# Performance work log

Measured on AMD Instinct MI355X. Metric: run time of the kernel, lower is better.

Reference implementation:

```python
import math
import jax
import jax.numpy as jnp
from jax import lax
import numpy as np

D_MODEL = 1024
BATCH = 16
SEQ = 4096
DEPTH = 2

CTX_LEN = 256
GRID_W = 64

SWA_HEADS = 4
SWA_KV_HEADS = 2
SWA_HEAD_DIM = 64
SWA_WINDOW = 128
SWA_BLOCK = 128
DN_HEADS = 4
DN_HEAD_DIM = 64
DN_CONV = 5
DN_CHUNK = 64
RET_HEADS = 4
RET_QK_DIM = 32
RET_V_DIM = 64
RET_CHUNK = 64
MLA_HEADS = 4
MLA_Q_RANK = 256
MLA_KV_RANK = 128
MLA_NOPE_DIM = 64
MLA_ROPE_DIM = 32
MLA_V_DIM = 64
MLA_BLOCK = 128

D_FF = 4 * D_MODEL
ROPE_BASE = 10000.0
NORM_EPS = 1e-6
LN_EPS = 1e-5
DEEPNORM_ALPHA = (2 * DEPTH) ** 0.25
DEEPNORM_BETA = (8 * DEPTH) ** -0.25

SWA_Q = SWA_HEADS * SWA_HEAD_DIM
SWA_KV = SWA_KV_HEADS * SWA_HEAD_DIM
DN_W = DN_HEADS * DN_HEAD_DIM
RET_QK = RET_HEADS * RET_QK_DIM
RET_V = RET_HEADS * RET_V_DIM
MLA_OUT = MLA_HEADS * MLA_V_DIM
MIX_WIDTH = SWA_Q + DN_W + RET_V + MLA_OUT
IN_SPLITS = (SWA_Q, SWA_KV, SWA_KV, 3 * DN_W, DN_W, 4 * DN_HEADS, RET_QK, RET_QK, RET_V, RET_V,
             MLA_Q_RANK, MLA_KV_RANK, MLA_ROPE_DIM)
IN_WIDTH = sum(IN_SPLITS)


F32 = jnp.float32


def layer_norm(x, g, b):
    xf = x.astype(F32)
    mu = jnp.mean(xf, axis=-1, keepdims=True)
    var = jnp.mean(jnp.square(xf - mu), axis=-1, keepdims=True)
    return ((xf - mu) * lax.rsqrt(var + LN_EPS) * g.astype(F32) + b.astype(F32)).astype(x.dtype)


def rms_norm(x, g):
    xf = x.astype(F32)
    return (xf * lax.rsqrt(jnp.mean(xf * xf, axis=-1, keepdims=True) + NORM_EPS) * g.astype(F32)).astype(x.dtype)


def head_layer_norm(o, g):
    b_, t_, h_, d_ = o.shape
    mu = jnp.mean(o, axis=-1, keepdims=True)
    var = jnp.mean(jnp.square(o - mu), axis=-1, keepdims=True)
    return ((o - mu) * lax.rsqrt(var + NORM_EPS)).reshape(b_, t_, h_ * d_) * g.astype(F32)


def l2norm(t):
    return t * lax.rsqrt(jnp.sum(t * t, axis=-1, keepdims=True) + NORM_EPS)


def rope_freqs(dim):
    return ROPE_BASE ** (-jnp.arange(0, dim, 2, dtype=F32) / dim)


def axial_rope(rows, rot_dim):
    row = jnp.broadcast_to(jnp.arange(rows, dtype=F32)[:, None], (rows, GRID_W)).reshape(-1)
    col = jnp.broadcast_to(jnp.arange(GRID_W, dtype=F32)[None, :], (rows, GRID_W)).reshape(-1)
    inv = rope_freqs(rot_dim // 2)
    ang = jnp.concatenate([row[:, None] * inv, col[:, None] * inv], axis=-1)
    return jnp.cos(ang), jnp.sin(ang)


def sequence_rope(n_tok, rot_dim):
    ang = jnp.arange(n_tok, dtype=F32)[:, None] * rope_freqs(rot_dim)
    return jnp.cos(ang), jnp.sin(ang)


def apply_rope(x, cos, sin):
    xf = x.astype(F32)
    x1, x2 = jnp.split(xf, 2, axis=-1)
    c = cos[:, None, :]
    s = sin[:, None, :]
    return jnp.concatenate([x1 * c - x2 * s, x1 * s + x2 * c], axis=-1).astype(x.dtype)


def _flip_t(t):
    return jnp.flip(t, axis=2)


def _split_columns(z):
    idx = np.cumsum(np.array(IN_SPLITS))[:-1].tolist()
    return jnp.split(z, idx, axis=-1)


def short_conv(x, w):
    k_width, ch = w.shape
    pad = k_width // 2
    return lax.conv_general_dilated(x, w[:, None, :].astype(x.dtype), window_strides=(1,),
                                    padding=[(pad, pad)], dimension_numbers=('NWC', 'WIO', 'NWC'),
                                    feature_group_count=ch)


def swa_group(q, k, v, qc, kc, vc, sink, cos, sin, with_ctx_out):
    b_, s_, _ = q.shape
    l_ = kc.shape[1]
    grp = SWA_HEADS // SWA_KV_HEADS
    w_ = SWA_BLOCK
    nb = s_ // w_
    d = SWA_HEAD_DIM
    scale = d ** -0.5
    q = apply_rope(q.reshape(b_, s_, SWA_HEADS, d), cos, sin).reshape(b_, nb, w_, SWA_KV_HEADS, grp, d)
    k = apply_rope(k.reshape(b_, s_, SWA_KV_HEADS, d), cos, sin)
    v = v.reshape(b_, s_, SWA_KV_HEADS, d)
    kc = kc.reshape(b_, l_, SWA_KV_HEADS, d)
    vc = vc.reshape(b_, l_, SWA_KV_HEADS, d)

    def band(t):
        tp = jnp.pad(t, ((0, 0), (w_, w_), (0, 0), (0, 0))).reshape(b_, nb + 2, w_, SWA_KV_HEADS, d)
        return jnp.concatenate([tp[:, :-2], tp[:, 1:-1], tp[:, 2:]], axis=2)

    kb, vb = band(k), band(v)
    qpos = jnp.arange(s_).reshape(nb, w_)
    kpos = (jnp.arange(nb) * w_ - w_)[:, None] + jnp.arange(3 * w_)[None, :]
    rel = kpos[:, None, :] - qpos[:, :, None]
    valid = (jnp.abs(rel) <= SWA_WINDOW) & (kpos >= 0)[:, None, :] & (kpos < s_)[:, None, :]
    sink_hg = sink.astype(F32).reshape(SWA_KV_HEADS, grp)
    s_loc = jnp.where(valid, jnp.einsum('bnqhgd,bnkhd->bhgnqk', q, kb).astype(F32) * scale, -jnp.inf)
    s_ctx = jnp.einsum('bnqhgd,bkhd->bhgnqk', q, kc).astype(F32) * scale
    s_sink = jnp.broadcast_to(sink_hg[None, :, :, None, None, None], s_ctx.shape[:-1] + (1,))
    p = jax.nn.softmax(jnp.concatenate([s_loc, s_ctx, s_sink], axis=-1), axis=-1).astype(v.dtype)
    y = (jnp.einsum('bhgnqk,bnkhd->bnqhgd', p[..., :3 * w_], vb)
         + jnp.einsum('bhgnqk,bkhd->bnqhgd', p[..., 3 * w_:3 * w_ + l_], vc)).reshape(b_, s_, SWA_Q)
    yc = None
    if with_ctx_out:
        qcg = qc.reshape(b_, l_, SWA_KV_HEADS, grp, d)
        sc = jnp.einsum('bqhgd,bkhd->bhgqk', qcg, kc).astype(F32) * scale
        ss = jnp.broadcast_to(sink_hg[None, :, :, None, None], sc.shape[:-1] + (1,))
        pc = jax.nn.softmax(jnp.concatenate([sc, ss], axis=-1), axis=-1).astype(vc.dtype)
        yc = jnp.einsum('bhgqk,bkhd->bqhgd', pc[..., :l_], vc).reshape(b_, l_, SWA_Q)
    return y, yc


def _delta_update(s, w_i, u_i, kt_i, gl_i):
    v_new = u_i - jnp.einsum('bhcd,bhde->bhce', w_i, s)
    s_new = s * jnp.exp(gl_i)[..., None, None] + jnp.einsum('bhcd,bhce->bhde', kt_i, v_new)
    return s_new, v_new


def gated_delta_chunked(q, k, v, log_g, beta, state0):
    b_, h_, t_, dk = k.shape
    dv = v.shape[-1]
    c_ = DN_CHUNK
    n = t_ // c_
    k = k.reshape(b_, h_, n, c_, dk)
    v = v.reshape(b_, h_, n, c_, dv)
    g_cum = jnp.cumsum(log_g.reshape(b_, h_, n, c_), axis=-1)
    beta = beta.reshape(b_, h_, n, c_, 1)
    incl = jnp.tril(jnp.ones((c_, c_), bool))
    strict = jnp.tril(jnp.ones((c_, c_), bool), -1)
    decay = jnp.exp(jnp.where(incl, g_cum[..., :, None] - g_cum[..., None, :], -jnp.inf))
    kb = k * beta
    a_mat = jnp.where(strict, jnp.einsum('bhncd,bhnsd->bhncs', kb, k) * decay, 0.0)
    lhs = a_mat + jnp.eye(c_, dtype=a_mat.dtype)
    rhs = jnp.concatenate([kb * jnp.exp(g_cum)[..., None], v * beta], axis=-1)
    wu = lax.linalg.triangular_solve(lhs, rhs, left_side=True, lower=True)
    w, u = wu[..., :dk], wu[..., dk:]
    g_last = g_cum[..., -1]
    k_tail = k * jnp.exp(g_last[..., None] - g_cum)[..., None]
    chunks = lambda t: jnp.moveaxis(t, 2, 0)
    if q is None:
        def step_state(s, inp):
            s_new, _ = _delta_update(s, *inp)
            return s_new, None
        s_last, _ = lax.scan(step_state, state0, (chunks(w), chunks(u), chunks(k_tail), chunks(g_last)))
        return None, s_last
    q = q.reshape(b_, h_, n, c_, dk)
    qk = jnp.einsum('bhncd,bhnsd->bhncs', q, k) * decay
    q_dec = q * jnp.exp(g_cum)[..., None]

    def step(s, inp):
        w_i, u_i, kt_i, gl_i, qd_i, qk_i = inp
        s_new, v_new = _delta_update(s, w_i, u_i, kt_i, gl_i)
        o_i = jnp.einsum('bhcd,bhde->bhce', qd_i, s) + jnp.einsum('bhcs,bhse->bhce', qk_i, v_new)
        return s_new, o_i

    s_last, o = lax.scan(step, state0, (chunks(w), chunks(u), chunks(k_tail), chunks(g_last),
                                        chunks(q_dec), chunks(qk)))
    return jnp.moveaxis(o, 0, 2).reshape(b_, h_, t_, dv), s_last


def deltanet_group(qkv, z, ab, qkv_c, z_c, ab_c, conv_w, a_log, dt_bias, norm_g, with_ctx_out):
    def prep(qkv_, ab_):
        b_, t_, _ = qkv_.shape
        y = jax.nn.silu(short_conv(qkv_, conv_w)).astype(F32)
        q, k, v = [t.reshape(b_, t_, DN_HEADS, DN_HEAD_DIM).transpose(0, 2, 1, 3) for t in jnp.split(y, 3, axis=-1)]
        q = l2norm(q) * DN_HEAD_DIM ** -0.5
        k = l2norm(k)
        ab_ = ab_.astype(F32).reshape(b_, t_, 2, 2, DN_HEADS)
        log_g = -jnp.exp(a_log.astype(F32)) * jax.nn.softplus(ab_[:, :, :, 0] + dt_bias.astype(F32))
        beta = jax.nn.sigmoid(ab_[:, :, :, 1])
        return q, k, v, log_g.transpose(2, 0, 3, 1), beta.transpose(2, 0, 3, 1)

    def out(o, z_):
        b_, t_, _ = z_.shape
        o = rms_norm(o.transpose(0, 2, 1, 3), norm_g) * jax.nn.silu(z_.astype(F32)).reshape(b_, t_, DN_HEADS, DN_HEAD_DIM)
        return o.reshape(b_, t_, DN_W).astype(z_.dtype)

    qc, kc, vc, lgc, bc = prep(qkv_c, ab_c)
    q, k, v, lg, bt = prep(qkv, ab)
    zero = jnp.zeros((qkv.shape[0], DN_HEADS, DN_HEAD_DIM, DN_HEAD_DIM), F32)
    oc_f, s_f = gated_delta_chunked(qc if with_ctx_out else None, kc, vc, lgc[0], bc[0], zero)
    oc_b, s_b = gated_delta_chunked(_flip_t(qc) if with_ctx_out else None, _flip_t(kc), _flip_t(vc),
                                    _flip_t(lgc[1]), _flip_t(bc[1]), zero)
    o_f, _ = gated_delta_chunked(q, k, v, lg[0], bt[0], s_f)
    o_b, _ = gated_delta_chunked(_flip_t(q), _flip_t(k), _flip_t(v), _flip_t(lg[1]), _flip_t(bt[1]), s_b)
    y = out(o_f + _flip_t(o_b), z)
    yc = out(oc_f + _flip_t(oc_b), z_c) if with_ctx_out else None
    return y, yc

# ... rest of the reference not shown
```

## Files before the change

### kernel.hip

```cpp
#include <hip/hip_runtime.h>
#include <hip/hip_cooperative_groups.h>
#include <cstdio>
namespace cg = cooperative_groups;

#define DI __device__ __forceinline__
typedef unsigned short u16;
typedef unsigned int u32;
using bf16x8 = __attribute__((ext_vector_type(8))) short;
using s16x4 = __attribute__((ext_vector_type(4))) short;
using f32x16 = __attribute__((ext_vector_type(16))) float;
typedef __bf16 bfv2 __attribute__((ext_vector_type(2)));
typedef float flv2 __attribute__((ext_vector_type(2)));
#define MFMA(a, b, c) __builtin_amdgcn_mfma_f32_32x32x16_bf16((a), (b), (c), 0, 0, 0)
#define VHALF ((int)__builtin_amdgcn_readfirstlane((int)(threadIdx.x >> 8)))
#define VTID ((int)(threadIdx.x & 255))
#define VB ((int)(blockIdx.x * 2 + VHALF))
#define VG ((int)(gridDim.x * 2))

constexpr int NB = 16, TT = 4096, LC = 256, DM = 1024, NLAT = NB * TT, NCTX = NB * LC, ROWS = NLAT + NCTX;
constexpr int ZW = 2816, DFF = 4096, NPOS = TT + LC;
constexpr int AP = 1152;
constexpr int WP = 1152;
constexpr int WP2 = 4224;
constexpr int HP = 4224;
// ... 172 lines not shown
#pragma unroll
        for (int j = 0; j < 2; ++j)
#pragma unroll
          for (int g = 0; g < 16; ++g) Cs[(i * 32 + crow(g, h)) * CSL + wn * 64 + j * 32 + r] = acc[i][j][g];
    }
    __syncthreads();
    epi(half);
  }
}

constexpr int CSW = 264;
template <typename Epi>
DI void gemm_tile512(const u16* __restrict__ A, int lda, const u16* __restrict__ Bt, int ldb, int K, char* lds_all, Epi epi) {
  constexpr int STG = 2 * 256 * GS;
  u16* S0 = (u16*)lds_all;
  float* Cs = (float*)lds_all;
  int tid_ = threadIdx.x;
  asm volatile("" : "+v"(tid_));
  const int tid = tid_, wave = tid >> 6, lane = tid & 63, r = lane & 31, h = lane >> 5;
  const int wm = wave >> 2, wn = wave & 3;
  f32x16 acc[4][2];
#pragma unroll
  for (int i = 0; i < 4; ++i)
#pragma unroll
    for (int j = 0; j < 2; ++j) acc[i][j] = zero16();
  const int lrow = tid >> 3, lcol = (tid & 7) * 8;
  const u16* Ap = A + (size_t)lrow * lda + lcol;
  const u16* Bp = Bt + (size_t)lrow * ldb + lcol;
  u16* Sw = S0 + lrow * GS + lcol;
  u32x4 ra[4], rb[4];
#define G5_LOAD(k0)                                                                 \
  {                                                                                 \
    _Pragma("unroll") for (int i_ = 0; i_ < 4; ++i_) ra[i_] = ldg16(Ap + (size_t)(i_ * 64) * lda + (k0)); \
    _Pragma("unroll") for (int i_ = 0; i_ < 4; ++i_) rb[i_] = ldg16(Bp + (size_t)(i_ * 64) * ldb + (k0)); \
  }
#define G5_STORE(s)                                                                 \
  {                                                                                 \
    _Pragma("unroll") for (int i_ = 0; i_ < 4; ++i_) *(u32x4*)(Sw + (s) * STG + i_ * 64 * GS) = ra[i_]; \
    _Pragma("unroll") for (int i_ = 0; i_ < 4; ++i_) *(u32x4*)(Sw + (s) * STG + 256 * GS + i_ * 64 * GS) = rb[i_]; \
  }
#define G5_COMPUTE(s)                                                                             \
  {                                                                                               \
    const u16* As_ = S0 + (s) * STG;                                                              \
    const u16* Bs_ = As_ + 256 * GS;                                                              \
    _Pragma("unroll") for (int ks = 0; ks < 4; ++ks) {                                            \
      bf16x8 fa[4], fb[2];                                                                        \
      _Pragma("unroll") for (int i_ = 0; i_ < 4; ++i_)                                            \
        fa[i_] = *(const bf16x8*)(As_ + (wm * 128 + i_ * 32 + r) * GS + ks * 16 + 8 * h);         \
      _Pragma("unroll") for (int j_ = 0; j_ < 2; ++j_)                                            \
        fb[j_] = *(const bf16x8*)(Bs_ + (wn * 64 + j_ * 32 + r) * GS + ks * 16 + 8 * h);          \
      _Pragma("unroll") for (int i_ = 0; i_ < 4; ++i_)                                            \
        _Pragma("unroll") for (int j_ = 0; j_ < 2; ++j_) acc[i_][j_] = MFMA(fa[i_], fb[j_], acc[i_][j_]); \
    }                                                                                             \
  }
  const int nk = K >> 6;
  __syncthreads();
  G5_LOAD(0);
  G5_STORE(0);
  G5_LOAD(64);
  __syncthreads();
  for (int kt = 0; kt + 2 < nk; ++kt) {
    const int cur = kt & 1;
    G5_STORE(cur ^ 1);
    G5_LOAD((kt + 2) << 6);
    G5_COMPUTE(cur);
    __syncthreads();
  }
  {
    const int cur = (nk - 2) & 1;
    G5_STORE(cur ^ 1);
    G5_COMPUTE(cur);
    __syncthreads();
    G5_COMPUTE(cur ^ 1);
  }
#pragma unroll 1
  for (int half = 0; half < 2; ++half) {
    __syncthreads();
    if (wm == half) {
#pragma unroll
      for (int i = 0; i < 4; ++i)
#pragma unroll
        for (int j = 0; j < 2; ++j)
#pragma unroll
          for (int g = 0; g < 16; ++g) Cs[(i * 32 + crow(g, h)) * CSW + wn * 64 + j * 32 + r] = acc[i][j][g];
    }
    __syncthreads();
    epi(half);
  }
}

DI void wtrans_tile(const float* __restrict__ src, int K, int N, u16* __restrict__ dst, int ldw, int tk, int tn,
                    const float* __restrict__ kscale, char* lds) {
  float* t = (float*)lds;
  int tid_ = VTID;
  asm volatile("" : "+v"(tid_));
  const int tid = tid_, j = tid & 63, i0 = tid >> 6;
  const int k0 = tk * 64, n0 = tn * 64;
  __syncthreads();
#pragma unroll
  for (int q = 0; q < 16; ++q) {
    int i = i0 + 4 * q;
    float v = (n0 + j < N) ? src[(size_t)(k0 + i) * N + n0 + j] : 0.f;
    if (kscale) v *= kscale[k0 + i];
    t[i * 65 + j] = v;
  }
  __syncthreads();
#pragma unroll 4
  for (int q = 0; q < 16; ++q) {
    int jj = i0 + 4 * q;
    dst[(size_t)(n0 + jj) * ldw + k0 + j] = f2bf(t[j * 65 + jj]);
  }
}

DI void ada_tile(const Params& p, int layer, int cg64, char* lds) {
  float* sc = (float*)lds;
  int tid_ = VTID;
  asm volatile("" : "+v"(tid_));
  const int tid = tid_;
  __syncthreads();
  for (int e = tid; e < 17 * 1024; e += 256) {
    int bi = e >> 10, k = e & 1023;
    float v = bi < 16 ? p.c[bi * 1024 + k] : p.c_ctx[k];
    sc[e] = siluf(v);
  }
  __syncthreads();
  const int col = tid & 63, kq = tid >> 6;
  const int n = cg64 * 64 + col;
  const float* w = p.ada_w + (size_t)layer * 1024 * 6144 + n;
  float acc[17];
#pragma unroll
  for (int i = 0; i < 17; ++i) acc[i] = 0.f;
#pragma unroll 8
  for (int kk = 0; kk < 256; ++kk) {
    int k = kq * 256 + kk;
    float wv = w[(size_t)k * 6144];
#pragma unroll
    for (int i = 0; i < 17; ++i) acc[i] += sc[i * 1024 + k] * wv;
  }
  __syncthreads();
  float* red = (float*)lds;
#pragma unroll
  for (int i = 0; i < 17; ++i) red[(kq * 17 + i) * 64 + col] = acc[i];
  __syncthreads();
  float* mod = (float*)(p.ws + O_MOD) + (size_t)layer * 17 * 6144;
  for (int e = tid; e < 17 * 64; e += 256) {
    int bi = e >> 6, cc = e & 63;
    float s = red[(0 * 17 + bi) * 64 + cc] + red[(1 * 17 + bi) * 64 + cc] + red[(2 * 17 + bi) * 64 + cc] +
              red[(3 * 17 + bi) * 64 + cc];
    int nn = cg64 * 64 + cc;
    mod[bi * 6144 + nn] = s + p.ada_b[layer * 6144 + nn];
  }
}

DI void phase0a(const Params& p, char* lds) {
  int tid_ = VTID;
  asm volatile("" : "+v"(tid_));
  const int tid = tid_;
  for (int t = VB; t < 6544; t += VG) {
    if (t < 6096) {
      int layer = t / 3048, q = t % 3048;
      if (q < 704) {
        wtrans_tile(p.w_in + (size_t)layer * 1024 * 2736, 1024, 2736, (u16*)(p.ws + O_WIN + layer * SZ_WIN), WP, q / 44, q % 44,
                    nullptr, lds);
      } else if (q < 960) {
        q -= 704;
        wtrans_tile(p.w_out + (size_t)layer * 1024 * 1024, 1024, 1024, (u16*)(p.ws + O_WOUT + layer * SZ_WOUT), WP, q / 16, q % 16,
                    nullptr, lds);
      } else if (q < 1984) {
        q -= 960;
        wtrans_tile(p.w_ff1 + (size_t)layer * 1024 * 4096, 1024, 4096, (u16*)(p.ws + O_WFF1 + layer * SZ_WFF), WP, q / 64, q % 64,
                    nullptr, lds);
      } else if (q < 3008) {
        q -= 1984;
        wtrans_tile(p.w_ff2 + (size_t)layer * 4096 * 1024, 4096, 1024, (u16*)(p.ws + O_WFF2 + layer * SZ_WFF), WP2, q / 16, q % 16,
                    nullptr, lds);
      } else if (q < 3032) {
        q -= 3008;
        wtrans_tile(p.mla_w_uq + (size_t)layer * 256 * 384, 256, 384, (u16*)(p.ws + O_WUQ + layer * SZ_WUQ), 256, q / 6, q % 6,
                    p.mla_q_norm + layer * 256, lds);
      } else {
        q -= 3032;
        wtrans_tile(p.mla_w_ukv + (size_t)layer * 128 * 512, 128, 512, (u16*)(p.ws + O_WUKV + layer * SZ_WUKV), 128, q / 8, q % 8,
                    p.mla_kv_norm + layer * 128, lds);
      }
    } else if (t < 6288) {
      int q = t - 6096;
      ada_tile(p, q / 96, q % 96, lds);
    } else {
      int q = t - 6288;
      float2* tab = (float2*)(p.ws + O_TAB);
      for (int e = q * 1024 + tid; e < (q + 1) * 1024; e += 256) {
        int tok = e >> 6, i = e & 63;
        float ang;
        if (i < 32) {
          int f = i & 15;
          float inv = powf(10000.f, -(float)(2 * f) / 32.f);
          ang = (float)(i < 16 ? (tok >> 6) : (tok & 63)) * inv;
        } else if (i < 48) {
          int f = i - 32;
          float inv = powf(10000.f, -(float)(2 * f) / 32.f);
          ang = (float)tok * inv;
        } else {
          int f = (i - 48) & 7;
          float inv = powf(10000.f, -(float)(2 * f) / 16.f);
          ang = (float)((i - 48) < 8 ? (tok >> 6) : (tok & 63)) * inv;
        }
        float sn, cs;
        sincosf(ang, &sn, &cs);
        tab[e] = make_float2(cs, sn);
      }
    }
  }
}

DI void modulate_rows(const Params& p, int layer_mod, int nrows) {
  int tid_ = VTID;
  asm volatile("" : "+v"(tid_));
  const int tid = tid_, wave = tid >> 6, lane = tid & 63;
  const float* mod = (const float*)(p.ws + O_MOD) + (size_t)layer_mod * 17 * 6144;
  u16* act = (u16*)(p.ws + O_ACT);
  const int stride = VG * 4;
  for (int row0 = VB * 4 + wave; row0 < nrows; row0 += 2 * stride) {
    const int row1 = row0 + stride;
    const bool has1 = row1 < nrows;
    float4 va[4], vb[4];
#pragma unroll
    for (int i = 0; i < 4; ++i) {
      va[i] = *(const float4*)(xrow0(p, row0) + (i * 64 + lane) * 4);
      vb[i] = has1 ? *(const float4*)(xrow0(p, row1) + (i * 64 + lane) * 4) : make_float4(0.f, 0.f, 0.f, 0.f);
    }
#pragma unroll
    for (int rr = 0; rr < 2; ++rr) {
      if (rr == 1 && !has1) break;
      const int row = rr ? row1 : row0;
      const float* m = mod + rowb(row) * 6144;
#pragma unroll
      for (int i = 0; i < 4; ++i) {
        int col = (i * 64 + lane) * 4;
        float4 v = rr ? vb[i] : va[i];
        float4 sh = *(const float4*)(m + col);
        float4 sc = *(const float4*)(m + 1024 + col);
        uint2 o;
        o.x = pack2(v.x * (1.f + sc.x) + sh.x, v.y * (1.f + sc.y) + sh.y);
        o.y = pack2(v.z * (1.f + sc.z) + sh.z, v.w * (1.f + sc.w) + sh.w);
        *(uint2*)(act + (size_t)row * AP + col) = o;
      }
    }
  }
}

DI void ln_rows(const Params& p, const float* g, const float* bb, int nrows, int mod_layer, int sh_chunk, bool write_act) {
  int tid_ = VTID;
  asm volatile("" : "+v"(tid_));
  const int tid = tid_, wave = tid >> 6, lane = tid & 63;
  u16* act = (u16*)(p.ws + O_ACT);
  const int stride = VG * 4;
  for (int row0 = VB * 4 + wave; row0 < nrows; row0 += 2 * stride) {
    const int row1 = row0 + stride;
    const bool has1 = row1 < nrows;
    float4 va[4], vb[4];
    float sa = 0.f, sb = 0.f;
#pragma unroll
    for (int i = 0; i < 4; ++i) {
      va[i] = *(const float4*)(xrow(p, row0) + (i * 64 + lane) * 4);
      vb[i] = has1 ? *(const float4*)(xrow(p, row1) + (i * 64 + lane) * 4) : make_float4(0.f, 0.f, 0.f, 0.f);
    }
#pragma unroll
    for (int i = 0; i < 4; ++i) {
      sa += va[i].x + va[i].y + va[i].z + va[i].w;
      sb += vb[i].x + vb[i].y + vb[i].z + vb[i].w;
    }
    const float ma = wave_sum(sa) * (1.f / 1024.f), mb = wave_sum(sb) * (1.f / 1024.f);
    float qa = 0.f, qb = 0.f;
#pragma unroll
    for (int i = 0; i < 4; ++i) {
      va[i].x -= ma; va[i].y -= ma; va[i].z -= ma; va[i].w -= ma;
      vb[i].x -= mb; vb[i].y -= mb; vb[i].z -= mb; vb[i].w -= mb;
      qa += va[i].x * va[i].x + va[i].y * va[i].y + va[i].z * va[i].z + va[i].w * va[i].w;
      qb += vb[i].x * vb[i].x + vb[i].y * vb[i].y + vb[i].z * vb[i].z + vb[i].w * vb[i].w;
    }
    const float ra = rsqrtf(wave_sum(qa) * (1.f / 1024.f) + 1e-5f), rb = rsqrtf(wave_sum(qb) * (1.f / 1024.f) + 1e-5f);
#pragma unroll
    for (int rr = 0; rr < 2; ++rr) {
      if (rr == 1 && !has1) break;
      const int row = rr ? row1 : row0;
      const float rstd = rr ? rb : ra;
      float* dst = xrow(p, row);
      if (write_act && lane == 0) ((float2*)(p.ws + O_ST))[row] = make_float2(rr ? mb : ma, rstd);
      const float* m = (const float*)(p.ws + O_MOD) + (size_t)mod_layer * 17 * 6144 + rowb(row) * 6144 + sh_chunk * 1024;
#pragma unroll
      for (int i = 0; i < 4; ++i) {
        int col = (i * 64 + lane) * 4;
        float4 v = rr ? vb[i] : va[i];
        float4 gg = *(const float4*)(g + col);
        float4 bv = *(const float4*)(bb + col);
        float4 y;
        y.x = v.x * rstd * gg.x + bv.x; y.y = v.y * rstd * gg.y + bv.y;
        y.z = v.z * rstd * gg.z + bv.z; y.w = v.w * rstd * gg.w + bv.w;
        if (!write_act) *(float4*)(dst + col) = y;
        if (write_act) {
          float4 sh = *(const float4*)(m + col);
          float4 sc = *(const float4*)(m + 1024 + col);
          uint2 o;
          o.x = pack2(y.x * (1.f + sc.x) + sh.x, y.y * (1.f + sc.y) + sh.y);
          o.y = pack2(y.z * (1.f + sc.z) + sh.z, y.w * (1.f + sc.w) + sh.w);
          *(uint2*)(act + (size_t)row * AP + col) = o;
        }
      }
    }
  }
}

DI void gemm_phase(const Params& p, int layer, int mode, int nrows, char* lds_all) {
  int tid_ = threadIdx.x;
  asm volatile("" : "+v"(tid_));
  const int tid = tid_;
  const float* Cs = (const float*)lds_all;
  int ntn, K, lda, ldb;
  const u16 *A, *Bt;
  if (mode == 0) { ntn = 11; K = 1024; lda = AP; ldb = WP; A = (const u16*)(p.ws + O_ACT); Bt = (const u16*)(p.ws + O_WIN + layer * SZ_WIN); }
  else if (mode == 1) { ntn = 4; K = 1024; lda = AP; ldb = WP; A = (const u16*)(p.ws + O_ACT); Bt = (const u16*)(p.ws + O_WOUT + layer * SZ_WOUT); }
  else if (mode == 2) { ntn = 16; K = 1024; lda = AP; ldb = WP; A = (const u16*)(p.ws + O_ACT); Bt = (const u16*)(p.ws + O_WFF1 + layer * SZ_WFF); }
  else { ntn = 4; K = 4096; lda = HP; ldb = WP2; A = (const u16*)(p.ws + O_Z); Bt = (const u16*)(p.ws + O_WFF2 + layer * SZ_WFF); }
  const int ntm = nrows >> 8;
  const float* mod = (const float*)(p.ws + O_MOD) + (size_t)layer * 17 * 6144;
  const bool swz = (gridDim.x & 7) == 0;
  const int xcd = swz ? (blockIdx.x & 7) : 0, nx = swz ? 8 : 1;
  const int jb = swz ? (blockIdx.x >> 3) : blockIdx.x, nj = swz ? (gridDim.x >> 3) : gridDim.x;
  const int per = 2 * ntn, nsr = ntm >> 1;
  for (int i = jb;; i += nj) {
    const int srl = i / per, rem = i - srl * per;
    const int sr = xcd + nx * srl;
    if (sr >= nsr) break;
    const int tn = rem >> 1, tm = sr * 2 + (rem & 1);
    const int m0 = tm * 256, n0 = tn * 256;
    gemm_tile512(A + (size_t)m0 * lda, lda, Bt + (size_t)n0 * ldb, ldb, K, lds_all, [&](int half) {
      for (int idx = tid; idx < 128 * 64; idx += 512) {
        const int rr = idx >> 6, c4 = (idx & 63) * 4;
        const int row = m0 + half * 128 + rr, col = n0 + c4;
        float4 v = *(const float4*)(Cs + rr * CSW + c4);
        if (mode == 0) {
          uint2 o;
// ... 634 lines not shown
      st_transp(R1, LS, kk, wm, wn, r, h);
      st_transp(R2, LS, T, wm, wn, r, h);
    }
    __syncthreads();
    for (int k = 1; k < 6; ++k) {
      f32x16 M = mm64t<4>(R1, LS, R2, LS, wm, wn, r, h, lane);
      st_transp(R4, LS, M, wm, wn, r, h);
      __syncthreads();
      f32x16 X = mm64t<4>(R2, LS, R4, LS, wm, wn, r, h, lane);
      {
        const int s = wn * 32 + r;
#pragma unroll
        for (int g = 0; g < 16; ++g) {
          int c = wm * 32 + crow(g, h);
          if ((c >> (k + 1)) == (s >> (k + 1)) && (c >> k) != (s >> k)) T[g] -= X[g];
        }
      }
      __syncthreads();
      st_transp(R2, LS, T, wm, wn, r, h);
      __syncthreads();
    }
    {
      const float fb0 = bt[lc], fk0 = fb0 * __expf(gc[lc]);
      const float fb1 = bt[lc + 32], fk1 = fb1 * __expf(gc[lc + 32]);
      st8s(R1 + lc * LS + lp, ck0, fk0);
      st8s(R1 + (lc + 32) * LS + lp, ck1, fk1);
      st8s(R3 + lc * LS + lp, cv0, fb0);
      st8s(R3 + (lc + 32) * LS + lp, cv1, fb1);
    }
    __syncthreads();
    f32x16 W = mm64x<4, true, true>(R2, LS, R1, LS, wm, wn, r, h, lane);
    f32x16 U = mm64x<4, true, true>(R2, LS, R3, LS, wm, wn, r, h, lane);
    st_transp(R4, LS, W, wm, wn, r, h);
    __syncthreads();
    {
      f32x16 ws = mm64t<4>(R4, LS, St, LS, wm, wn, r, h, lane);
#pragma unroll
      for (int g = 0; g < 16; ++g) U[g] -= ws[g];
      st_transp(R1, LS, U, wm, wn, r, h);
    }
    *(uint4*)(R2 + lc * LS + lp) = cq0;
    *(uint4*)(R2 + (lc + 32) * LS + lp) = cq1;
    st8s(R5 + lc * LS + lp, ck0, __expf(gl - gc[lc]));
    st8s(R5 + (lc + 32) * LS + lp, ck1, __expf(gl - gc[lc + 32]));
    __syncthreads();
    {
      f32x16 qk = mm64<4>(R2, LS, kA, LS, wm, wn, r, h);
      const int s = wn * 32 + r;
      const float gs = gc[s];
#pragma unroll
      for (int g = 0; g < 16; ++g) {
        int c = wm * 32 + crow(g, h);
        qk[g] = (s <= c) ? qk[g] * __expf(gc[c] - gs) : 0.f;
      }
      st_transp(R3, LS, qk, wm, wn, r, h);
    }
    __syncthreads();
    {
      f32x16 o1 = mm64<4>(R2, LS, St, LS, wm, wn, r, h);
      f32x16 o2 = mm64t<4>(R3, LS, R1, LS, wm, wn, r, h, lane);
      f32x16 sn = mm64x<4, true, false>(R5, LS, R1, LS, wm, wn, r, h, lane);
      const float egl = __expf(gl);
#pragma unroll
      for (int g = 0; g < 16; ++g) {
        int c = wm * 32 + crow(g, h);
        float ov = o1[g] * __expf(gc[c]) + o2[g];
        OUT[(size_t)rowof(n, c) * opitch + hh * 64 + wn * 32 + r] = f2bf(ov);
        S[g] = S[g] * egl + sn[g];
      }
    }
    __syncthreads();
    st_transp(St, LS, S, wm, wn, r, h);
  }
}

DI void ret_chain(const Params& p, int layer, int chain, char* lds) {
  int tid_ = VTID;
  asm volatile("" : "+v"(tid_));
  const int tid = tid_, wave = tid >> 6, lane = tid & 63, r = lane & 31, h = lane >> 5;
  const int wm = wave >> 1, wn = wave & 1;
  const int b = chain >> 3, hh = (chain >> 1) & 3, dir = chain & 1;
  constexpr int L4 = 40;
  u16* qA = (u16*)lds;
  u16* kA = qA + 64 * L4;
  u16* ks = kA + 64 * L4;
  u16* vs = ks + 64 * LS;
  u16* QK = vs + 64 * LS;
  u16* Rt = QK + 64 * LS;
  const u16* QC = (const u16*)(p.ws + O_QC);
  const u16* KC = (const u16*)(p.ws + O_KC);
  const u16* Z = (const u16*)(p.ws + O_Z);
  u16* OUT = dir ? (u16*)(p.ws + O_ORB) : (u16*)(p.ws + O_ACT) + 512;
  const int opitch = dir ? 256 : AP;
  const int lc = tid >> 2, lp4 = (tid & 3) * 8;
  const int vc = tid >> 3, vp = (tid & 7) * 8;
  const float lg = log1pf(-expf(p.ret_l1m[layer * 8 + dir * 4 + hh]));
  f32x16 R = zero16();
  auto rowof = [&](int n, int c) -> int {
    int cn, base, len;
    if (n < 4) { cn = n; base = NLAT + b * LC; len = LC; } else { cn = n - 4; base = b * TT; len = TT; }
    int pos = cn * 64 + c;
    return base + (dir ? len - 1 - pos : pos);
  };
  uint4 pq, pk, pv0, pv1;
#define RET_LOAD(n)                                                                                   \
  {                                                                                                   \
    const int row_ = rowof((n), lc);                                                                  \
    pq = *(const uint4*)(QC + (size_t)row_ * 128 + hh * 32 + lp4);                                    \
    pk = *(const uint4*)(KC + (size_t)row_ * 128 + hh * 32 + lp4);                                    \
    pv0 = *(const uint4*)(Z + (size_t)rowof((n), vc) * ZW + C_CV + hh * 64 + vp);                     \
    pv1 = *(const uint4*)(Z + (size_t)rowof((n), vc + 32) * ZW + C_CV + hh * 64 + vp);                \
  }
  RET_LOAD(0);
  for (int n = 0; n < 68; ++n) {
    __syncthreads();
    *(uint4*)(qA + lc * L4 + lp4) = pq;
    *(uint4*)(kA + lc * L4 + lp4) = pk;
    st8s(ks + lc * L4 + lp4, pk, __expf((float)(63 - lc) * lg));
    *(uint4*)(vs + vc * LS + vp) = pv0;
    *(uint4*)(vs + (vc + 32) * LS + vp) = pv1;
    if (wm == 0) st_transp(Rt, L4, R, wm, wn, r, h);
    if (n + 1 < 68) RET_LOAD(n + 1);
    __syncthreads();
    {
      f32x16 qk = mm64<2>(qA, L4, kA, L4, wm, wn, r, h);
      const int s = wn * 32 + r;
#pragma unroll
      for (int g = 0; g < 16; ++g) {
        int c = wm * 32 + crow(g, h);
        qk[g] = (s <= c) ? qk[g] * __expf((float)(c - s) * lg) : 0.f;
      }
      st_transp(QK, LS, qk, wm, wn, r, h);
    }
    __syncthreads();
    {
      f32x16 o1 = mm64x<4, true, true>(QK, LS, vs, LS, wm, wn, r, h, lane);
      f32x16 o2 = mm64<2>(qA, L4, Rt, L4, wm, wn, r, h);
      const float gch = __expf(64.f * lg);
#pragma unroll
      for (int g = 0; g < 16; ++g) {
        int c = wm * 32 + crow(g, h);
        float ov = o1[g] + __expf((float)(c + 1) * lg) * o2[g];
        OUT[(size_t)rowof(n, c) * opitch + hh * 64 + wn * 32 + r] = f2bf(ov);
      }
      if (wm == 0) {
        f32x16 rn = mm64x<4, true, true>(ks, L4, vs, LS, wm, wn, r, h, lane);
#pragma unroll
        for (int g = 0; g < 16; ++g) R[g] = R[g] * gch + rn[g];
      }
    }
  }
}

DI void mixer_phase(const Params& p, int layer, char* lds, char* lds_all, int* s_tile) {
  int* cnt = (int*)(p.ws + O_CNT) + layer;
  const int nattn = layer == 0 ? 2176 : 2048;
  const int total = 128 + 128 + 2 * nattn;
  for (;;) {
    __syncthreads();
    if (threadIdx.x == 0) *s_tile = atomicAdd(cnt, 1);
    __syncthreads();
    const int t = 2 * (*s_tile) + VHALF;
    if (t >= total) break;
    if (t < 128) dn_chain(p, t, lds);
    else if (t < 256) ret_chain(p, layer, t - 128, lds);
    else if (t < 256 + nattn) mla_attn(p, t - 256, lds_all);
    else swa_attn(p, layer, t - 256 - nattn, lds_all);
  }
}

DI void dn_finalize(const Params& p, int layer, int nrows) {
  int tid_ = VTID;
  asm volatile("" : "+v"(tid_));
  const int tid = tid_;
  const u16* OB = (const u16*)(p.ws + O_OB);
  const u16* Z = (const u16*)(p.ws + O_Z);
  u16* act = (u16*)(p.ws + O_ACT);
  const int ntask = nrows * 32, stride = VG * 256;
  for (int id0 = VB * 256 + tid; id0 < ntask; id0 += 4 * stride) {
    u32x4 a[4], b[4], z[4];
#pragma unroll
    for (int u = 0; u < 4; ++u) {
      const int id = id0 + u * stride;
      const bool ok = id < ntask;
      const int row = ok ? (id >> 5) : 0, c8 = id & 31;
      a[u] = ldg16(act + (size_t)row * AP + 256 + c8 * 8);
      b[u] = ldg16(OB + (size_t)row * 256 + c8 * 8);
      z[u] = ldg16(Z + (size_t)row * ZW + C_BZ + c8 * 8);
    }
#pragma unroll
    for (int u = 0; u < 4; ++u) {
      const int id = id0 + u * stride;
      const int row = id >> 5, c8 = id & 31;
      float fa[8], fb[8], fz[8], o[8];
      unpack8(a[u], fa); unpack8(b[u], fb); unpack8(z[u], fz);
      float ss = 0.f;
#pragma unroll
      for (int e = 0; e < 8; ++e) { o[e] = fa[e] + fb[e]; ss += o[e] * o[e]; }
      ss += __shfl_xor(ss, 1); ss += __shfl_xor(ss, 2); ss += __shfl_xor(ss, 4);
      const float rn = rsqrtf(ss * (1.f / 64.f) + 1e-6f);
      const float4 g0 = *(const float4*)(p.dn_norm_g + layer * 64 + (c8 & 7) * 8), g1 = *(const float4*)(p.dn_norm_g + layer * 64 + (c8 & 7) * 8 + 4);
      const float gg[8] = {g0.x, g0.y, g0.z, g0.w, g1.x, g1.y, g1.z, g1.w};
#pragma unroll
      for (int e = 0; e < 8; ++e) o[e] = o[e] * rn * gg[e] * siluf(fz[e]);
      if (id < ntask) *(u32x4*)(act + (size_t)row * AP + 256 + c8 * 8) = pack8(o);
    }
  }
  const u16* ORB = (const u16*)(p.ws + O_ORB);
  for (int id0 = VB * 256 + tid; id0 < ntask; id0 += 4 * stride) {
    u32x4 a[4], b[4], z[4];
#pragma unroll
    for (int u = 0; u < 4; ++u) {
      const int id = id0 + u * stride;
      const bool ok = id < ntask;
      const int row = ok ? (id >> 5) : 0, c8 = id & 31;
      a[u] = ldg16(act + (size_t)row * AP + 512 + c8 * 8);
      b[u] = ldg16(ORB + (size_t)row * 256 + c8 * 8);
      z[u] = ldg16(Z + (size_t)row * ZW + C_CG + c8 * 8);
    }
#pragma unroll
    for (int u = 0; u < 4; ++u) {
      const int id = id0 + u * stride;
      const int row = id >> 5, c8 = id & 31;
      float fa[8], fb[8], fz[8], o[8];
      unpack8(a[u], fa); unpack8(b[u], fb); unpack8(z[u], fz);
      float sm = 0.f;
#pragma unroll
      for (int e = 0; e < 8; ++e) { o[e] = fa[e] + fb[e]; sm += o[e]; }
      sm += __shfl_xor(sm, 1); sm += __shfl_xor(sm, 2); sm += __shfl_xor(sm, 4);
      const float mean = sm * (1.f / 64.f);
      float ss = 0.f;
#pragma unroll
      for (int e = 0; e < 8; ++e) { o[e] -= mean; ss += o[e] * o[e]; }
      ss += __shfl_xor(ss, 1); ss += __shfl_xor(ss, 2); ss += __shfl_xor(ss, 4);
      const float rn = rsqrtf(ss * (1.f / 64.f) + 1e-6f);
      const float4 g0 = *(const float4*)(p.ret_norm_g + layer * 256 + c8 * 8), g1 = *(const float4*)(p.ret_norm_g + layer * 256 + c8 * 8 + 4);
      const float gg[8] = {g0.x, g0.y, g0.z, g0.w, g1.x, g1.y, g1.z, g1.w};
#pragma unroll
      for (int e = 0; e < 8; ++e) o[e] = o[e] * rn * gg[e] * siluf(fz[e]);
      if (id < ntask) *(u32x4*)(act + (size_t)row * AP + 512 + c8 * 8) = pack8(o);
    }
  }
}

DI void gbar(const Params& p, unsigned& target) {
  unsigned* bar = (unsigned*)(p.ws + O_CNT + 128);
  target += gridDim.x;
  __syncthreads();
  if (threadIdx.x == 0) {
    __builtin_amdgcn_fence(__ATOMIC_RELEASE, "agent");
    __hip_atomic_fetch_add(bar, 1u, __ATOMIC_RELAXED, __HIP_MEMORY_SCOPE_AGENT);
    while (__hip_atomic_load(bar, __ATOMIC_RELAXED, __HIP_MEMORY_SCOPE_AGENT) < target) __builtin_amdgcn_s_sleep(2);
    __builtin_amdgcn_fence(__ATOMIC_ACQUIRE, "agent");
  }
  __syncthreads();
}

__global__ void __launch_bounds__(512, 2) fwd_megakernel(Params p) {
  __shared__ __attribute__((aligned(16))) char lds_all[2 * LDS_BYTES];
  __shared__ int s_tile;
  char* lds = lds_all + VHALF * LDS_BYTES;
  cg::grid_group grid = cg::this_grid();
  if (p.ws == nullptr) grid.sync();
  unsigned bt = 0;
  phase0a(p, lds);
  gbar(p, bt);
  modulate_rows(p, 0, ROWS);
  gbar(p, bt);
  for (int layer = 0; layer < 2; ++layer) {
    const int nrows = layer == 0 ? ROWS : NLAT;
    gemm_phase(p, layer, 0, ROWS, lds_all);
    gbar(p, bt);
    prep_phase(p, layer, lds);
    gbar(p, bt);
    mixer_phase(p, layer, lds, lds_all, &s_tile);
    gbar(p, bt);
    dn_finalize(p, layer, nrows);
    gbar(p, bt);
    gemm_phase(p, layer, 1, nrows, lds_all);
    gbar(p, bt);
    ln_rows(p, p.ln1_g + layer * DM, p.ln1_b + layer * DM, nrows, layer, 3, true);
    gbar(p, bt);
    gemm_phase(p, layer, 2, nrows, lds_all);
    gbar(p, bt);
    gemm_phase(p, layer, 3, nrows, lds_all);
    gbar(p, bt);
    ln_rows(p, p.ln2_g + layer * DM, p.ln2_b + layer * DM, nrows, layer == 0 ? 1 : 0, 0, layer == 0);
    if (layer == 0) gbar(p, bt);
  }
}

extern "C" void kernel_launch(void* const* d_in, const int* in_sizes, int n_in, void* d_out, int out_size, void* d_ws,
                              size_t ws_size, hipStream_t stream) {
  static int grid_blocks = 0;
  if (!grid_blocks) {
    int dev = 0, cus = 0, per_cu = 0;
    hipGetDevice(&dev);
    hipDeviceGetAttribute(&cus, hipDeviceAttributeMultiprocessorCount, dev);
    hipOccupancyMaxActiveBlocksPerMultiprocessor(&per_cu, fwd_megakernel, 512, 0);
    if (per_cu < 1) per_cu = 1;
    if (per_cu > 1) per_cu = 1;
    grid_blocks = cus * per_cu;
    if (ws_size < WS_END) fprintf(stderr, "kernel_launch: workspace too small: %zu < %zu\n", ws_size, (size_t)WS_END);
  }
  Params p{};
  const float** f = (const float**)&p;
  for (int i = 0; i < 25; ++i) f[i] = (const float*)d_in[i];
  p.out = (float*)d_out;
  p.ws = (unsigned char*)d_ws;
  hipMemsetAsync((char*)d_ws + O_CNT, 0, 256, stream);
  void* args[] = {&p};
  hipError_t e = hipLaunchCooperativeKernel((void*)fwd_megakernel, dim3(grid_blocks), dim3(512), args, 0, stream);
  if (e != hipSuccess) fprintf(stderr, "cooperative launch failed: %s (grid %d)\n", hipGetErrorString(e), grid_blocks);
}
```

Measured before the change: 8.026 ms.

## Defer weight transposes into mixer phase and fuse DN/retention finalize per head pair

Phase 0 now transposes only the weights needed first (layer-0 input projection and MLA up-projections). The rest of the weight transpose tiles are appended as extra work items to the layer-0 mixer work queue, where they fill idle blocks alongside the attention and recurrence tasks. The separate dn_finalize phase and its grid barrier are removed. Each DeltaNet and retention chain task now normalises and gates its own head-pair output right after computing it. This removes a grid-wide pass and a barrier, but adds per-chain finalize work and relies on the chain tasks fully covering the rows the old phase handled.

```diff
diff --git a/kernel.hip b/kernel.hip
--- a/kernel.hip
+++ b/kernel.hip
@@ -348,42 +348,49 @@
   }
 }
 
+DI void wtile(const Params& p, int layer, int q, char* lds) {
+  if (q < 704) {
+    wtrans_tile(p.w_in + (size_t)layer * 1024 * 2736, 1024, 2736, (u16*)(p.ws + O_WIN + layer * SZ_WIN), WP, q / 44, q % 44,
+                nullptr, lds);
+  } else if (q < 960) {
+    q -= 704;
+    wtrans_tile(p.w_out + (size_t)layer * 1024 * 1024, 1024, 1024, (u16*)(p.ws + O_WOUT + layer * SZ_WOUT), WP, q / 16, q % 16,
+                nullptr, lds);
+  } else if (q < 1984) {
+    q -= 960;
+    wtrans_tile(p.w_ff1 + (size_t)layer * 1024 * 4096, 1024, 4096, (u16*)(p.ws + O_WFF1 + layer * SZ_WFF), WP, q / 64, q % 64,
+                nullptr, lds);
+  } else if (q < 3008) {
+    q -= 1984;
+    wtrans_tile(p.w_ff2 + (size_t)layer * 4096 * 1024, 4096, 1024, (u16*)(p.ws + O_WFF2 + layer * SZ_WFF), WP2, q / 16, q % 16,
+                nullptr, lds);
+  } else if (q < 3032) {
+    q -= 3008;
+    wtrans_tile(p.mla_w_uq + (size_t)layer * 256 * 384, 256, 384, (u16*)(p.ws + O_WUQ + layer * SZ_WUQ), 256, q / 6, q % 6,
+                p.mla_q_norm + layer * 256, lds);
+  } else {
+    q -= 3032;
+    wtrans_tile(p.mla_w_ukv + (size_t)layer * 128 * 512, 128, 512, (u16*)(p.ws + O_WUKV + layer * SZ_WUKV), 128, q / 8, q % 8,
+                p.mla_kv_norm + layer * 128, lds);
+  }
+}
+DI void wtile_deferred(const Params& p, int d, char* lds) {
+  if (d < 2304) wtile(p, 0, 704 + d, lds);
+  else wtile(p, 1, d - 2304, lds);
+}
+
 DI void phase0a(const Params& p, char* lds) {
   int tid_ = VTID;
   asm volatile("" : "+v"(tid_));
   const int tid = tid_;
-  for (int t = VB; t < 6544; t += VG) {
-    if (t < 6096) {
-      int layer = t / 3048, q = t % 3048;
-      if (q < 704) {
-        wtrans_tile(p.w_in + (size_t)layer * 1024 * 2736, 1024, 2736, (u16*)(p.ws + O_WIN + layer * SZ_WIN), WP, q / 44, q % 44,
-                    nullptr, lds);
-      } else if (q < 960) {
-        q -= 704;
-        wtrans_tile(p.w_out + (size_t)layer * 1024 * 1024, 1024, 1024, (u16*)(p.ws + O_WOUT + layer * SZ_WOUT), WP, q / 16, q % 16,
-                    nullptr, lds);
-      } else if (q < 1984) {
-        q -= 960;
-        wtrans_tile(p.w_ff1 + (size_t)layer * 1024 * 4096, 1024, 4096, (u16*)(p.ws + O_WFF1 + layer * SZ_WFF), WP, q / 64, q % 64,
-                    nullptr, lds);
-      } else if (q < 3008) {
-        q -= 1984;
-        wtrans_tile(p.w_ff2 + (size_t)layer * 4096 * 1024, 4096, 1024, (u16*)(p.ws + O_WFF2 + layer * SZ_WFF), WP2, q / 16, q % 16,
-                    nullptr, lds);
-      } else if (q < 3032) {
-        q -= 3008;
-        wtrans_tile(p.mla_w_uq + (size_t)layer * 256 * 384, 256, 384, (u16*)(p.ws + O_WUQ + layer * SZ_WUQ), 256, q / 6, q % 6,
-                    p.mla_q_norm + layer * 256, lds);
-      } else {
-        q -= 3032;
-        wtrans_tile(p.mla_w_ukv + (size_t)layer * 128 * 512, 128, 512, (u16*)(p.ws + O_WUKV + layer * SZ_WUKV), 128, q / 8, q % 8,
-                    p.mla_kv_norm + layer * 128, lds);
-      }
-    } else if (t < 6288) {
-      int q = t - 6096;
+  for (int t = VB; t < 1192; t += VG) {
+    if (t < 744) {
+      wtile(p, 0, t < 704 ? t : 3008 + (t - 704), lds);
+    } else if (t < 936) {
+      int q = t - 744;
       ada_tile(p, q / 96, q % 96, lds);
     } else {
-      int q = t - 6288;
+      int q = t - 936;
       float2* tab = (float2*)(p.ws + O_TAB);
       for (int e = q * 1024 + tid; e < (q + 1) * 1024; e += 256) {
         int tok = e >> 6, i = e & 63;
@@ -1324,20 +1331,69 @@
   }
 }
 
+DI void pair_finalize(const Params& p, int layer, int kind, int b, int hh) {
+  int ltid_ = threadIdx.x;
+  asm volatile("" : "+v"(ltid_));
+  const int ltid = ltid_;
+  const u16* Z = (const u16*)(p.ws + O_Z);
+  const u16* BW = (const u16*)(p.ws + (kind ? O_ORB : O_OB));
+  u16* act = (u16*)(p.ws + O_ACT);
+  const int acol = kind ? 512 : 256, zcol = kind ? C_CG : C_BZ;
+  const float* gp = kind ? p.ret_norm_g + layer * 256 + hh * 64 + (ltid & 7) * 8 : p.dn_norm_g + layer * 64 + (ltid & 7) * 8;
+  const float4 g0 = *(const float4*)gp, g1 = *(const float4*)(gp + 4);
+  const float gg[8] = {g0.x, g0.y, g0.z, g0.w, g1.x, g1.y, g1.z, g1.w};
+  const int c8 = hh * 8 + (ltid & 7);
+  __syncthreads();
+#pragma unroll 1
+  for (int j0 = 0; j0 < 68; j0 += 4) {
+    u32x4 a[4], bw[4], z[4];
+#pragma unroll
+    for (int u = 0; u < 4; ++u) {
+      const int rr = (ltid + 512 * (j0 + u)) >> 3;
+      const int row = rr < TT ? b * TT + rr : NLAT + b * LC + (rr - TT);
+      a[u] = ldg16(act + (size_t)row * AP + acol + c8 * 8);
+      bw[u] = ldg16(BW + (size_t)row * 256 + c8 * 8);
+      z[u] = ldg16(Z + (size_t)row * ZW + zcol + c8 * 8);
+    }
+#pragma unroll
+    for (int u = 0; u < 4; ++u) {
+      const int rr = (ltid + 512 * (j0 + u)) >> 3;
+      const int row = rr < TT ? b * TT + rr : NLAT + b * LC + (rr - TT);
+      float fa[8], fb[8], fz[8], o[8];
+      unpack8(a[u], fa); unpack8(bw[u], fb); unpack8(z[u], fz);
+      float sm = 0.f;
+#pragma unroll
+      for (int e = 0; e < 8; ++e) { o[e] = fa[e] + fb[e]; sm += o[e]; }
+      sm += __shfl_xor(sm, 1); sm += __shfl_xor(sm, 2); sm += __shfl_xor(sm, 4);
+      const float mean = kind ? sm * (1.f / 64.f) : 0.f;
+      float ss = 0.f;
+#pragma unroll
+      for (int e = 0; e < 8; ++e) { o[e] -= mean; ss += o[e] * o[e]; }
+      ss += __shfl_xor(ss, 1); ss += __shfl_xor(ss, 2); ss += __shfl_xor(ss, 4);
+      const float rn = rsqrtf(ss * (1.f / 64.f) + 1e-6f);
+#pragma unroll
+      for (int e = 0; e < 8; ++e) o[e] = o[e] * rn * gg[e] * siluf(fz[e]);
+      *(u32x4*)(act + (size_t)row * AP + acol + c8 * 8) = pack8(o);
+    }
+  }
+}
+
 DI void mixer_phase(const Params& p, int layer, char* lds, char* lds_all, int* s_tile) {
   int* cnt = (int*)(p.ws + O_CNT) + layer;
   const int nattn = layer == 0 ? 2176 : 2048;
-  const int total = 128 + 128 + 2 * nattn;
+  const int nwork = 128 + 128 + 2 * nattn;
+  const int total = nwork + (layer == 0 ? 5352 : 0);
   for (;;) {
     __syncthreads();
     if (threadIdx.x == 0) *s_tile = atomicAdd(cnt, 1);
     __syncthreads();
     const int t = 2 * (*s_tile) + VHALF;
     if (t >= total) break;
-    if (t < 128) dn_chain(p, t, lds);
-    else if (t < 256) ret_chain(p, layer, t - 128, lds);
+    if (t < 128) { dn_chain(p, t, lds); pair_finalize(p, layer, 0, t >> 3, (t >> 1) & 3); }
+    else if (t < 256) { ret_chain(p, layer, t - 128, lds); pair_finalize(p, layer, 1, (t - 128) >> 3, ((t - 128) >> 1) & 3); }
     else if (t < 256 + nattn) mla_attn(p, t - 256, lds_all);
-    else swa_attn(p, layer, t - 256 - nattn, lds_all);
+    else if (t < nwork) swa_attn(p, layer, t - 256 - nattn, lds_all);
+    else wtile_deferred(p, t - nwork, lds);
   }
 }
 
@@ -1447,8 +1503,6 @@
     gbar(p, bt);
     mixer_phase(p, layer, lds, lds_all, &s_tile);
     gbar(p, bt);
-    dn_finalize(p, layer, nrows);
-    gbar(p, bt);
     gemm_phase(p, layer, 1, nrows, lds_all);
     gbar(p, bt);
     ln_rows(p, p.ln1_g + layer * DM, p.ln1_b + layer * DM, nrows, layer, 3, true);
```

After: 7.982 ms. Within noise of the previous version (-0.6%).
